# Kernel optimization log

Measured on AMD Instinct MI355X. Metric: run time of the kernel, lower is better.

The kernel has to match this reference:

```python
"""Hybrid parallel-branch decoder layer (Griffin-style gated merge) with two token mixers:
(A) LongNet-style dilated sliding-window attention with partial rotary and
(B) an S5-style complex-diagonal MIMO state-space layer, followed by a SwiGLU FFN
and a Gemma-3n-style gated per-layer input embedding. All mixing is causal.

Inputs:  x (BATCH, SEQ, D_MODEL) f32, p (DEPTH, BATCH, SEQ, 256) f32,
         positions (BATCH, SEQ) int32, plus per-layer parameters stacked on a DEPTH axis.
Output:  (BATCH, SEQ, D_MODEL).
"""
import math
import jax, jax.numpy as jnp
from jax import lax

D_MODEL = 1024
BATCH = 1
SEQ = 16384
DEPTH = 1

HEAD_DIM = 128
HEADS_PER_GROUP = 4
ATTN_GROUPS = ((128, 1), (512, 4), (2048, 16))
N_ATTN_GROUPS = len(ATTN_GROUPS)
ATTN_HEADS = HEADS_PER_GROUP * N_ATTN_GROUPS
ATTN_QK_WIDTH = ATTN_HEADS * HEAD_DIM
ATTN_OUT_WIDTH = HEADS_PER_GROUP * HEAD_DIM
BLOCK = 128
ROPE_THETA = 500000.0
ROPE_DIM = HEAD_DIM // 4
SSM_WIDTH = 512
SSM_GROUP = 16
SSM_GROUPS = SSM_WIDTH // SSM_GROUP
SSM_STATE = 64
DT_MIN = 0.001
DT_MAX = 0.1
D_FF = -(-8 * D_MODEL // (3 * 256)) * 256
PLE_DIM = 256
EPS = 1e-6
IN_WIDTH = 3 * ATTN_QK_WIDTH + SSM_WIDTH + 2 * D_MODEL


def rmsnorm(x, g):
    xf = x.astype(jnp.float32)
    y = xf * lax.rsqrt(jnp.mean(xf * xf, axis=-1, keepdims=True) + EPS)
    return (y * g.astype(jnp.float32)).astype(x.dtype)


def partial_rotary(x, positions):
    half = ROPE_DIM // 2
    inv_freq = ROPE_THETA ** (-jnp.arange(half, dtype=jnp.float32) * 2.0 / ROPE_DIM)
    ang = positions.astype(jnp.float32)[..., None] * inv_freq
    cos = jnp.cos(ang)[:, :, None, :]
    sin = jnp.sin(ang)[:, :, None, :]
    xr = x[..., :ROPE_DIM].astype(jnp.float32)
    x1, x2 = xr[..., :half], xr[..., half:]
    rot = jnp.concatenate([x1 * cos - x2 * sin, x2 * cos + x1 * sin], axis=-1).astype(x.dtype)
    return jnp.concatenate([rot, x[..., ROPE_DIM:]], axis=-1)


def dilated_band_attention(q, k, v, dilation, band):
    """Causal dilated window attention: query t attends to t - j*dilation, j = 0..band.
    Keys are gathered by stride by splitting the sequence into `dilation` residue
    subsequences; inside each subsequence this is a causal band of width `band`,
    computed over 128-query blocks with the previous + current key block.
    q, k, v: (B, S, H, Dh). Returns out (B, S, H, Dh) f32 and log-denominator (B, S, H) f32."""
    B, S, H, Dh = q.shape
    L = S // dilation
    Lp = -(-L // BLOCK) * BLOCK
    nb = Lp // BLOCK

    def to_sub(t):
        t = jnp.moveaxis(t.reshape(B, L, dilation, H, Dh), 2, 1)
        t = jnp.pad(t, ((0, 0), (0, 0), (0, Lp - L), (0, 0), (0, 0)))
        return t.reshape(B, dilation, nb, BLOCK, H, Dh)

    def with_prev(t):
        prev = jnp.pad(t, ((0, 0), (0, 0), (1, 0), (0, 0), (0, 0), (0, 0)))[:, :, :-1]
        return jnp.concatenate([prev, t], axis=3)

    def from_sub(t):
        rest = t.shape[4:]
        t = t.reshape((B, dilation, Lp) + rest)[:, :, :L]
        return jnp.moveaxis(t, 1, 2).reshape((B, S) + rest)

    qb = to_sub(q)
    kk = with_prev(to_sub(k))
    vv = with_prev(to_sub(v))
    scale = 1.0 / math.sqrt(Dh)
    s = jnp.einsum('brnqhd,brnkhd->brnhqk', qb, kk,
                   preferred_element_type=jnp.float32) * scale
    qi = jnp.arange(BLOCK)[:, None]
    kj = jnp.arange(2 * BLOCK)[None, :]
    rel = BLOCK + qi - kj
    in_band = (rel >= 0) & (rel <= band)
    not_first = (jnp.arange(nb) > 0)[:, None, None]
    valid = in_band[None] & (not_first | (kj >= BLOCK)[None])
    s = jnp.where(valid[None, None, :, None], s, -jnp.inf)
    m = jnp.max(s, axis=-1, keepdims=True)
    pexp = jnp.exp(s - m)
    den = jnp.sum(pexp, axis=-1, keepdims=True)
    o = jnp.einsum('brnhqk,brnkhd->brnqhd', pexp, vv.astype(jnp.float32))
    o = o / jnp.swapaxes(den[..., 0], -1, -2)[..., None]
    lse = jnp.swapaxes(m[..., 0] + jnp.log(den[..., 0]), -1, -2)
    return from_sub(o), from_sub(lse)


def _complex_affine_combine(e1, e2):
    a1r, a1i, b1r, b1i = e1
    a2r, a2i, b2r, b2i = e2
    ar = a1r * a2r - a1i * a2i
    ai = a1r * a2i + a1i * a2r
    br = a2r * b1r - a2i * b1i + b2r
    bi = a2r * b1i + a2i * b1r + b2i
    return (ar, ai, br, bi)


def s5_ssm(u, a_re, a_im, log_dt, b_re, b_im, c_re, c_im, d_skip):
    """u: (B, S, SSM_WIDTH). Each group of 16 channels drives one 64-dim complex diagonal
    state (ZOH discretisation, per-group step). Returns Re(C h) + D*u, (B, S, SSM_WIDTH)."""
    B, S, _ = u.shape
    uf = u.astype(jnp.float32).reshape(B, S, SSM_GROUPS, SSM_GROUP)
    dt = jnp.exp(log_dt.astype(jnp.float32))[:, None]
    lr = a_re.astype(jnp.float32)
    li = a_im.astype(jnp.float32)
    mag = jnp.exp(lr * dt)
    bar_re = mag * jnp.cos(li * dt)
    bar_im = mag * jnp.sin(li * dt)
    nr = bar_re - 1.0
    ni = bar_im
    den = lr * lr + li * li
    z_re = (nr * lr + ni * li) / den
    z_im = (ni * lr - nr * li) / den
    br_ = b_re.astype(jnp.float32)
    bi_ = b_im.astype(jnp.float32)
    bb_re = z_re[..., None] * br_ - z_im[..., None] * bi_
    bb_im = z_re[..., None] * bi_ + z_im[..., None] * br_
    bu_re = jnp.einsum('bsgc,gpc->bsgp', uf, bb_re)
    bu_im = jnp.einsum('bsgc,gpc->bsgp', uf, bb_im)
    ar = jnp.broadcast_to(bar_re, bu_re.shape)
    ai = jnp.broadcast_to(bar_im, bu_im.shape)
    _, _, h_re, h_im = lax.associative_scan(_complex_affine_combine, (ar, ai, bu_re, bu_im), axis=1)
    y = (jnp.einsum('bsgp,gcp->bsgc', h_re, c_re.astype(jnp.float32))
         - jnp.einsum('bsgp,gcp->bsgc', h_im, c_im.astype(jnp.float32))
         + d_skip.astype(jnp.float32) * uf)
    return y.reshape(B, S, SSM_WIDTH).astype(u.dtype)


def hybrid_layer(h, p_l, positions, g_mix, w_in, a_re, a_im, log_dt, b_re, b_im, c_re, c_im,
                 d_skip, w_attn_proj, w_glu_a, w_glu_b, w_out, g_ffn, w_ffn_gate, w_ffn_up,
                 w_ffn_down, w_ple_gate, w_ple_proj):
    B, S, _ = h.shape
    n = rmsnorm(h, g_mix)
    z = n @ w_in
    o0 = ATTN_QK_WIDTH
    q = z[..., 0:o0].reshape(B, S, ATTN_HEADS, HEAD_DIM)
    k = z[..., o0:2 * o0].reshape(B, S, ATTN_HEADS, HEAD_DIM)
    v = z[..., 2 * o0:3 * o0].reshape(B, S, ATTN_HEADS, HEAD_DIM)
    o1 = 3 * o0
    u = z[..., o1:o1 + SSM_WIDTH]
    o2 = o1 + SSM_WIDTH
    gate_attn = jax.nn.sigmoid(z[..., o2:o2 + D_MODEL])
    gate_ssm = jax.nn.sigmoid(z[..., o2 + D_MODEL:o2 + 2 * D_MODEL])

    q = partial_rotary(q, positions)
    k = partial_rotary(k, positions)
    outs = []
    lses = []
    for gi, (window, dilation) in enumerate(ATTN_GROUPS):
        hs = slice(gi * HEADS_PER_GROUP, (gi + 1) * HEADS_PER_GROUP)
        o_g, l_g = dilated_band_attention(q[:, :, hs], k[:, :, hs], v[:, :, hs],
                                          dilation, window // dilation)
        outs.append(o_g)
        lses.append(l_g)
    wts = jax.nn.softmax(jnp.stack(lses, axis=0), axis=0)
    attn = jnp.sum(wts[..., None] * jnp.stack(outs, axis=0), axis=0)
    attn_d = attn.reshape(B, S, ATTN_OUT_WIDTH).astype(h.dtype) @ w_attn_proj

    y = jax.nn.gelu(s5_ssm(u, a_re, a_im, log_dt, b_re, b_im, c_re, c_im, d_skip))
    ssm_d = (y @ w_glu_a) * jax.nn.sigmoid(y @ w_glu_b)

    h = h + (gate_attn * attn_d + gate_ssm * ssm_d) @ w_out

    n2 = rmsnorm(h, g_ffn)
    h = h + (jax.nn.silu(n2 @ w_ffn_gate) * (n2 @ w_ffn_up)) @ w_ffn_down

    h = h + jax.nn.sigmoid(h @ w_ple_gate) * (p_l.astype(h.dtype) @ w_ple_proj)
    return h


def setup_inputs(seed: int = 0) -> dict:
    key = jax.random.key(seed)
    ks = jax.random.split(key, 26)
    f32 = jnp.float32

    def nrm(k, shape, fan_in):
        return jax.random.normal(k, shape, f32) * (fan_in ** -0.5)

    x = jax.random.normal(ks[0], (BATCH, SEQ, D_MODEL), f32)
    p = jax.random.normal(ks[1], (DEPTH, BATCH, SEQ, PLE_DIM), f32)
    positions = jnp.broadcast_to(jnp.arange(SEQ, dtype=jnp.int32)[None, :], (BATCH, SEQ))
    g_mix = 1.0 + 0.05 * jax.random.normal(ks[2], (DEPTH, D_MODEL), f32)
    w_in = nrm(ks[3], (DEPTH, D_MODEL, IN_WIDTH), D_MODEL)
    a_re = -0.5 + 0.01 * jax.random.normal(ks[4], (DEPTH, SSM_GROUPS, SSM_STATE), f32)
    a_im = (jnp.pi * jnp.arange(SSM_STATE, dtype=f32)[None, None, :]
            + 0.01 * jax.random.normal(ks[5], (DEPTH, SSM_GROUPS, SSM_STATE), f32))
    log_dt = jax.random.uniform(ks[6], (DEPTH, SSM_GROUPS), f32,
                                minval=math.log(DT_MIN), maxval=math.log(DT_MAX))
    b_re = nrm(ks[7], (DEPTH, SSM_GROUPS, SSM_STATE, SSM_GROUP), 2 * SSM_GROUP)
    b_im = nrm(ks[8], (DEPTH, SSM_GROUPS, SSM_STATE, SSM_GROUP), 2 * SSM_GROUP)
    c_re = nrm(ks[9], (DEPTH, SSM_GROUPS, SSM_GROUP, SSM_STATE), SSM_STATE)
    c_im = nrm(ks[10], (DEPTH, SSM_GROUPS, SSM_GROUP, SSM_STATE), SSM_STATE)
    d_skip = jax.random.normal(ks[11], (DEPTH, SSM_GROUPS, SSM_GROUP), f32)
    w_attn_proj = nrm(ks[12], (DEPTH, ATTN_OUT_WIDTH, D_MODEL), ATTN_OUT_WIDTH)
    w_glu_a = nrm(ks[13], (DEPTH, SSM_WIDTH, D_MODEL), SSM_WIDTH)
    w_glu_b = nrm(ks[14], (DEPTH, SSM_WIDTH, D_MODEL), SSM_WIDTH)
    w_out = nrm(ks[15], (DEPTH, D_MODEL, D_MODEL), D_MODEL)
    g_ffn = 1.0 + 0.05 * jax.random.normal(ks[16], (DEPTH, D_MODEL), f32)
    w_ffn_gate = nrm(ks[17], (DEPTH, D_MODEL, D_FF), D_MODEL)
    w_ffn_up = nrm(ks[18], (DEPTH, D_MODEL, D_FF), D_MODEL)
    w_ffn_down = nrm(ks[19], (DEPTH, D_FF, D_MODEL), D_FF)
    w_ple_gate = nrm(ks[20], (DEPTH, D_MODEL, D_MODEL), D_MODEL)
    w_ple_proj = nrm(ks[21], (DEPTH, PLE_DIM, D_MODEL), PLE_DIM)
    g_final = 1.0 + 0.05 * jax.random.normal(ks[22], (D_MODEL,), f32)
    return {"x": x, "p": p, "positions": positions, "g_mix": g_mix, "w_in": w_in,
            "a_re": a_re, "a_im": a_im, "log_dt": log_dt, "b_re": b_re, "b_im": b_im,
            "c_re": c_re, "c_im": c_im, "d_skip": d_skip, "w_attn_proj": w_attn_proj,
            "w_glu_a": w_glu_a, "w_glu_b": w_glu_b, "w_out": w_out, "g_ffn": g_ffn,
            "w_ffn_gate": w_ffn_gate, "w_ffn_up": w_ffn_up, "w_ffn_down": w_ffn_down,
            "w_ple_gate": w_ple_gate, "w_ple_proj": w_ple_proj, "g_final": g_final}


def reference(x, p, positions, g_mix, w_in, a_re, a_im, log_dt, b_re, b_im, c_re, c_im, d_skip,
              w_attn_proj, w_glu_a, w_glu_b, w_out, g_ffn, w_ffn_gate, w_ffn_up, w_ffn_down,
              w_ple_gate, w_ple_proj, g_final):
    h = x
    for i in range(DEPTH):
        h = hybrid_layer(h, p[i], positions, g_mix[i], w_in[i], a_re[i], a_im[i], log_dt[i],
                         b_re[i], b_im[i], c_re[i], c_im[i], d_skip[i], w_attn_proj[i],
                         w_glu_a[i], w_glu_b[i], w_out[i], g_ffn[i], w_ffn_gate[i], w_ffn_up[i],
                         w_ffn_down[i], w_ple_gate[i], w_ple_proj[i])
    return rmsnorm(h, g_final)
```

## Files before the change

kernel.hip:

```cpp
#include <hip/hip_runtime.h>
#include <hip/hip_cooperative_groups.h>
#include <cstdio>
#include <cstdint>
#include <cmath>
namespace cg = cooperative_groups;
namespace pg8 {
#define PG8_LAS __attribute__((address_space(3)))
typedef unsigned short bf16_t;
typedef short bf16x8 __attribute__((ext_vector_type(8)));
typedef float f32x4 __attribute__((ext_vector_type(4)));
typedef unsigned u32x4 __attribute__((ext_vector_type(4)));
constexpr int BM = 256, BK = 64, HALF = 128, HTB = HALF * BK * 2  , STAGE_BYTES = 8 * HTB, NXCD = 8, WGM = 8;

__host__ __device__ __forceinline__ int lds_byte(int r, int c) { const int st = (r >> 4) * 2 + (c >> 5), rr = r & 15, cc = c & 31, ob = rr * 64 + cc * 2; return st * 1024 + (ob ^ (((ob >> 9) & 1) << 5)); }
__host__ __device__ __forceinline__ void stage_rc(int b, int& R, int& C) { const int st = b / 1024, sb = b % 1024, swz = sb ^ (((sb >> 9) & 1) << 5); R = (st >> 1) * 16 + swz / 64; C = (st & 1) * 32 + (swz % 64) / 2; }
__host__ __device__ __forceinline__ int perm32(int rho) { const int n = rho >> 4, i = rho & 15; return 8 * (i >> 2) + 4 * n + (i & 3); }

struct Unit { int pm, pn; };
struct Gemm { const bf16_t* A; const bf16_t* Bt; int M, N, K; };

struct StaticOrder {
    int nM, nN, nwg, G, c;
    __host__ __device__ void init(int M, int N, int G_, int c_) { nM = M / BM; nN = N / BM; nwg = nM * nN; G = G_; c = c_; }
    __host__ __device__ bool next(int i, Unit& u) const {
// ... 328 lines not shown

struct EpiGlu {
    static constexpr bool PERM = true, AFTER_DRAIN = false;
    const bf16* GS; bf16* MRG;
    __device__ __forceinline__ void operator()(const f32x4 (&acc)[2][2][4][2], const pg8::Unit& u, int wr, int wc, int fr, int fq) const {
        const int row0 = u.pm * 256 + wr * 64 + fr, f0 = u.pn * 128 + wc * 32 + 8 * fq;
#pragma unroll
        for (int ai = 0; ai < 2; ++ai)
#pragma unroll
            for (int m = 0; m < 4; ++m) {
                const size_t off = (size_t)(row0 + ai * 128 + m * 16) * D + f0;
                const v4u g = *(const v4u*)(GS + off);
                const float gv[8] = {bflo(g.x), bfhi(g.x), bflo(g.y), bfhi(g.y), bflo(g.z), bfhi(g.z), bflo(g.w), bfhi(g.w)};
                float o[8];
#pragma unroll
                for (int n = 0; n < 2; ++n)
#pragma unroll
                    for (int j = 0; j < 4; ++j) o[4 * n + j] = gv[4 * n + j] * acc[ai][0][m][n][j] * sigmoidf_(acc[ai][1][m][n][j]);
                v4u w; w.x = pkbf(o[0], o[1]); w.y = pkbf(o[2], o[3]); w.z = pkbf(o[4], o[5]); w.w = pkbf(o[6], o[7]);
                *(v4u*)(MRG + off) = w;
            }
    }
};
struct EpiProj {
    static constexpr bool PERM = true, AFTER_DRAIN = false;
    const bf16* GA; bf16* MRG;
    __device__ __forceinline__ void operator()(const f32x4 (&acc)[2][2][4][2], const pg8::Unit& u, int wr, int wc, int fr, int fq) const {
        const int row0 = u.pm * 256 + wr * 64 + fr, c0 = u.pn * 256 + wc * 32 + 8 * fq;
#pragma unroll
        for (int ai = 0; ai < 2; ++ai)
#pragma unroll
            for (int m = 0; m < 4; ++m)
#pragma unroll
                for (int bj = 0; bj < 2; ++bj) {
                    const size_t off = (size_t)(row0 + ai * 128 + m * 16) * D + c0 + bj * 128;
                    const v4u g = *(const v4u*)(GA + off), p = *(const v4u*)(MRG + off);
                    const float gv[8] = {bflo(g.x), bfhi(g.x), bflo(g.y), bfhi(g.y), bflo(g.z), bfhi(g.z), bflo(g.w), bfhi(g.w)};
                    const float pv[8] = {bflo(p.x), bfhi(p.x), bflo(p.y), bfhi(p.y), bflo(p.z), bfhi(p.z), bflo(p.w), bfhi(p.w)};
                    float o[8];
#pragma unroll
                    for (int n = 0; n < 2; ++n)
#pragma unroll
                        for (int j = 0; j < 4; ++j) o[4 * n + j] = gv[4 * n + j] * acc[ai][bj][m][n][j] + pv[4 * n + j];
                    v4u w; w.x = pkbf(o[0], o[1]); w.y = pkbf(o[2], o[3]); w.z = pkbf(o[4], o[5]); w.w = pkbf(o[6], o[7]);
                    *(v4u*)(MRG + off) = w;
                }
    }
};
struct EpiStore {
    static constexpr bool PERM = true, AFTER_DRAIN = false;
    bf16* O; int ldc;
    __device__ __forceinline__ void operator()(const f32x4 (&acc)[2][2][4][2], const pg8::Unit& u, int wr, int wc, int fr, int fq) const {
        const int row0 = u.pm * 256 + wr * 64 + fr, c0 = u.pn * 256 + wc * 32 + 8 * fq;
#pragma unroll
        for (int ai = 0; ai < 2; ++ai)
#pragma unroll
            for (int m = 0; m < 4; ++m)
#pragma unroll
                for (int bj = 0; bj < 2; ++bj) {
                    const f32x4 v0 = acc[ai][bj][m][0], v1 = acc[ai][bj][m][1];
                    v4u w; w.x = pkbf(v0[0], v0[1]); w.y = pkbf(v0[2], v0[3]); w.z = pkbf(v1[0], v1[1]); w.w = pkbf(v1[2], v1[3]);
                    *(v4u*)(O + (size_t)(row0 + ai * 128 + m * 16) * ldc + c0 + bj * 128) = w;
                }
    }
};
template <int MODE, bool WB, bool SSQ> struct EpiRes {
    static constexpr bool PERM = false, AFTER_DRAIN = false;
    const float* base; float* out; bf16* ob; float* ssq; const bf16* PP;
    __device__ __forceinline__ void operator()(const f32x4 (&acc)[2][2][4][2], const pg8::Unit& u, int wr, int wc, int fr, int fq) const {
        const int row0 = u.pm * 256 + wr * 64 + fr, c0 = u.pn * 256 + wc * 32 + 4 * fq;
#pragma unroll
        for (int ai = 0; ai < 2; ++ai)
#pragma unroll
            for (int m = 0; m < 4; ++m) {
                const int row = row0 + ai * 128 + m * 16; float sq = 0.f;
#pragma unroll
                for (int bj = 0; bj < 2; ++bj)
#pragma unroll
                    for (int n = 0; n < 2; ++n) {
                        const size_t off = (size_t)row * D + c0 + bj * 128 + n * 16;
                        f32x4 a = acc[ai][bj][m][n];
                        if (MODE == 1) { const v2u pw = *(const v2u*)(PP + off); a[0] = sigmoidf_(a[0]) * bflo(pw.x); a[1] = sigmoidf_(a[1]) * bfhi(pw.x); a[2] = sigmoidf_(a[2]) * bflo(pw.y); a[3] = sigmoidf_(a[3]) * bfhi(pw.y); }
                        const f32x4 h = *(const f32x4*)(base + off) + a;
                        *(f32x4*)(out + off) = h;
                        if (WB) { v2u w; w.x = pkbf(h[0], h[1]); w.y = pkbf(h[2], h[3]); *(v2u*)(ob + off) = w; }
                        if (SSQ) sq += (h[0] * h[0] + h[1] * h[1]) + (h[2] * h[2] + h[3] * h[3]);
                    }
                if (SSQ) { sq += __shfl_xor(sq, 16); sq += __shfl_xor(sq, 32); if (fq == 0) ssq[(size_t)row * 16 + u.pn * 4 + wc] = sq; }
                asm volatile("" ::: "memory");
            }
    }
};
struct EpiSwiglu {
    static constexpr bool PERM = true, AFTER_DRAIN = false;
    const float* ssq; bf16* ACT;
    __device__ __forceinline__ void operator()(const f32x4 (&acc)[2][2][4][2], const pg8::Unit& u, int wr, int wc, int fr, int fq) const {
        const int row0 = u.pm * 256 + wr * 64 + fr, f0 = u.pn * 128 + wc * 32 + 8 * fq;
#pragma unroll
        for (int ai = 0; ai < 2; ++ai)
#pragma unroll
            for (int m = 0; m < 4; ++m) {
                const int row = row0 + ai * 128 + m * 16;
                const f32x4* sp = (const f32x4*)(ssq + (size_t)row * 16);
                const f32x4 s0 = sp[0], s1 = sp[1], s2 = sp[2], s3 = sp[3];
                const float tot = ((s0.x + s0.y) + (s0.z + s0.w)) + ((s1.x + s1.y) + (s1.z + s1.w)) + ((s2.x + s2.y) + (s2.z + s2.w)) + ((s3.x + s3.y) + (s3.z + s3.w));
                const float rs = 1.0f / sqrtf(tot * (1.0f / D) + EPS);
                float o[8];
#pragma unroll
                for (int n = 0; n < 2; ++n)
#pragma unroll
                    for (int j = 0; j < 4; ++j) { const float g = acc[ai][0][m][n][j] * rs, uu = acc[ai][1][m][n][j] * rs; o[4 * n + j] = g * sigmoidf_(g) * uu; }
                v4u w; w.x = pkbf(o[0], o[1]); w.y = pkbf(o[2], o[3]); w.z = pkbf(o[4], o[5]); w.w = pkbf(o[6], o[7]);
                *(v4u*)(ACT + (size_t)row * DFF + f0) = w;
            }
    }
};

constexpr int KV_STRIDE = 272;
constexpr int V_LDS_OFF = 256 * KV_STRIDE;
__device__ __forceinline__ void attn_unit(LAS unsigned char* lds, bf16* Q, const bf16* K, const bf16* V, float* LSE, int unit, int tid, int wid, int lane) {
    const int grp = unit >> 9, hh = (unit >> 7) & 3, rn = unit & 127;
    const int dl = grp == 0 ? 1 : (grp == 1 ? 4 : 16);
    const int r = rn % dl, n = rn / dl;
    const int col0 = (grp * 4 + hh) * 128;
    __syncthreads();
    {
        const int ch = tid & 15, rw = tid >> 4;
        for (int p0 = (n == 0 ? 128 : 0); p0 < 256; p0 += 128) {
            v4u kv[4], vv[4];
#pragma unroll
            for (int q = 0; q < 4; ++q) { const int kk = p0 + 32 * q + rw; const size_t tok = (size_t)((n - 1) * 128 + kk) * dl + r;
                kv[q] = *(const v4u*)(K + tok * QKW + col0 + ch * 8); vv[q] = *(const v4u*)(V + tok * QKW + col0 + ch * 8); }
#pragma unroll
            for (int q = 0; q < 4; ++q) { const int kk = p0 + 32 * q + rw;
                *(LAS v4u*)(lds + kk * KV_STRIDE + ch * 16) = kv[q]; *(LAS v4u*)(lds + V_LDS_OFF + kk * KV_STRIDE + ch * 16) = vv[q]; }
        }
    }
    __syncthreads();
    const int l16 = lane & 15, g = lane >> 4;
    const int qi = 16 * wid + l16;
    const size_t tokq = (size_t)(n * 128 + qi) * dl + r;
    bf16* qp = Q + tokq * QKW + col0;
    bf16x8 qf[4];
#pragma unroll
    for (int ks = 0; ks < 4; ++ks) qf[ks] = *(const bf16x8*)(qp + 32 * ks + 8 * g);
    f32x4 st[9];
    float mx = -INFINITY;
#pragma unroll
    for (int i = 0; i < 9; ++i) {
        const int c = wid + i;
        st[i] = (f32x4){0.f, 0.f, 0.f, 0.f};
        if (c >= 8 || n > 0) {
            const LAS unsigned char* kp = lds + (16 * c + l16) * KV_STRIDE + 16 * g;
#pragma unroll
            for (int ks = 0; ks < 4; ++ks) { const bf16x8 kf = *(const LAS bf16x8*)(kp + 64 * ks); st[i] = __builtin_amdgcn_mfma_f32_16x16x32_bf16(kf, qf[ks], st[i], 0, 0, 0); }
#pragma unroll
            for (int rr = 0; rr < 4; ++rr) { const int kk = 16 * c + 4 * g + rr; const bool ok = kk < 128 ? (kk >= qi) : (kk - 128 <= qi); st[i][rr] = ok ? st[i][rr] : -INFINITY; mx = fmaxf(mx, st[i][rr]); }
        } else {
            st[i] = (f32x4){-INFINITY, -INFINITY, -INFINITY, -INFINITY};
        }
    }
    mx = fmaxf(mx, __shfl_xor(mx, 16)); mx = fmaxf(mx, __shfl_xor(mx, 32));
    float den = 0.f; s16x4 pb[9];
#pragma unroll
    for (int i = 0; i < 9; ++i) {
        float p[4];
#pragma unroll
        for (int rr = 0; rr < 4; ++rr) { p[rr] = __builtin_amdgcn_exp2f(st[i][rr] - mx); den += p[rr]; }
        v2u w; w.x = pkbf(p[0], p[1]); w.y = pkbf(p[2], p[3]);
        pb[i] = __builtin_bit_cast(s16x4, w);
    }
    den += __shfl_xor(den, 16); den += __shfl_xor(den, 32);
    f32x4 ot[8];
#pragma unroll
    for (int nt = 0; nt < 8; ++nt) ot[nt] = (f32x4){0.f, 0.f, 0.f, 0.f};
#pragma unroll
    for (int i = 0; i < 9; ++i) {
        const int c = wid + i;
        if (c >= 8 || n > 0) {
            const LAS unsigned char* vp = lds + V_LDS_OFF + (16 * c + 4 * g + (l16 >> 2)) * KV_STRIDE + 8 * (l16 & 3);
#pragma unroll
            for (int nt = 0; nt < 8; ++nt) {
                const s16x4 vf = __builtin_bit_cast(s16x4, __builtin_amdgcn_ds_read_tr16_b64_v4i16((LAS s16x4*)(vp + 32 * nt)));
                ot[nt] = __builtin_amdgcn_mfma_f32_16x16x16bf16_1k(vf, pb[i], ot[nt], 0, 0, 0);
            }
        }
    }
    const float inv = 1.0f / den;
#pragma unroll
    for (int nt = 0; nt < 8; ++nt) { v2u w; w.x = pkbf(ot[nt][0] * inv, ot[nt][1] * inv); w.y = pkbf(ot[nt][2] * inv, ot[nt][3] * inv); *(v2u*)(qp + 16 * nt + 4 * g) = w; }
    if (g == 0) LSE[((size_t)grp * M + tokq) * 4 + hh] = mx + __builtin_amdgcn_logf(den);
}

__device__ __forceinline__ void merge_rows(const bf16* Q, const float* LSE, bf16* ATT, int gw, int NGW, int lane) {
    const int hh = lane >> 4, ch = lane & 15;
    for (int t = gw; t < M; t += NGW) {
        const float l0 = LSE[((size_t)0 * M + t) * 4 + hh], l1 = LSE[((size_t)1 * M + t) * 4 + hh], l2 = LSE[((size_t)2 * M + t) * 4 + hh];
        const float mx = fmaxf(l0, fmaxf(l1, l2));
        float w0 = __builtin_amdgcn_exp2f(l0 - mx), w1 = __builtin_amdgcn_exp2f(l1 - mx), w2 = __builtin_amdgcn_exp2f(l2 - mx);
        const float inv = 1.0f / (w0 + w1 + w2); w0 *= inv; w1 *= inv; w2 *= inv;
        const bf16* qb = Q + (size_t)t * QKW + hh * 128 + ch * 8;
        const v4u a = *(const v4u*)qb, b = *(const v4u*)(qb + 512), c = *(const v4u*)(qb + 1024);
        v4u o;
        o.x = pkbf(w0 * bflo(a.x) + w1 * bflo(b.x) + w2 * bflo(c.x), w0 * bfhi(a.x) + w1 * bfhi(b.x) + w2 * bfhi(c.x));
        o.y = pkbf(w0 * bflo(a.y) + w1 * bflo(b.y) + w2 * bflo(c.y), w0 * bfhi(a.y) + w1 * bfhi(b.y) + w2 * bfhi(c.y));
        o.z = pkbf(w0 * bflo(a.z) + w1 * bflo(b.z) + w2 * bflo(c.z), w0 * bfhi(a.z) + w1 * bfhi(b.z) + w2 * bfhi(c.z));
        o.w = pkbf(w0 * bflo(a.w) + w1 * bflo(b.w) + w2 * bflo(c.w), w0 * bfhi(a.w) + w1 * bfhi(b.w) + w2 * bfhi(c.w));
        *(v4u*)(ATT + (size_t)t * 512 + hh * 128 + ch * 8) = o;
    }
}

constexpr int SCH = 128, NCH = M / SCH;
struct SsmLane { float ar, ai; float bbr[16], bbi[16]; };
__device__ __forceinline__ void ssm_params(const Ptrs& P, int g, int p, SsmLane& L) {
    const float dt = expf(P.in[7][g]);
    const float lr = P.in[5][g * 64 + p], li = P.in[6][g * 64 + p];
    const float mag = expf(lr * dt); float sn, cs; sincos_acc(li * dt, sn, cs);
    L.ar = mag * cs; L.ai = mag * sn;
    const float nr = L.ar - 1.0f, ni = L.ai, den = lr * lr + li * li;
    const float zr = (nr * lr + ni * li) / den, zi = (ni * lr - nr * li) / den;
    const f32x4* br = (const f32x4*)(P.in[8] + (size_t)(g * 64 + p) * 16); const f32x4* bi = (const f32x4*)(P.in[9] + (size_t)(g * 64 + p) * 16);
#pragma unroll
    for (int q = 0; q < 4; ++q) { const f32x4 a = br[q], b = bi[q];
#pragma unroll
        for (int j = 0; j < 4; ++j) { L.bbr[4 * q + j] = zr * a[j] - zi * b[j]; L.bbi[4 * q + j] = zr * b[j] + zi * a[j]; } }
}
__device__ __forceinline__ void ssm_load_u(const float* U, int t0, int g, LAS float* ul, int lane) {
#pragma unroll
    for (int it = 0; it < 8; ++it) { const int row = it * 16 + (lane >> 2), q = lane & 3;
        const f32x4 v = *(const f32x4*)(U + (size_t)(t0 + row) * SSMW + g * 16 + 4 * q); *(LAS f32x4*)(ul + row * 16 + 4 * q) = v; }
    LDS_WAIT();
}
__device__ __forceinline__ void ssm_step(const SsmLane& L, const LAS float* urow, float& hr, float& hi) {
    const LAS f32x4* u4 = (const LAS f32x4*)urow;
    float bre = 0.f, bim = 0.f;
#pragma unroll
    for (int q = 0; q < 4; ++q) { const f32x4 u = u4[q];
#pragma unroll
        for (int j = 0; j < 4; ++j) { bre = fmaf(u[j], L.bbr[4 * q + j], bre); bim = fmaf(u[j], L.bbi[4 * q + j], bim); } }
    const float nr = fmaf(L.ar, hr, fmaf(-L.ai, hi, bre)), ni = fmaf(L.ar, hi, fmaf(L.ai, hr, bim));
    hr = nr; hi = ni;
}
__device__ __forceinline__ void ssm_pass1(const Ptrs& P, const float* U, f32x2* E, LAS unsigned char* lds, int gw, int NGW, int wave, int lane) {
    LAS float* ul = (LAS float*)(lds + wave * 16384);
    for (int unit = gw; unit < NCH * 32; unit += NGW) {
        const int g = unit & 31, c = unit >> 5;
        SsmLane L; ssm_params(P, g, lane, L);
        ssm_load_u(U, c * SCH, g, ul, lane);
        float hr = 0.f, hi = 0.f;
#pragma unroll 4
        for (int t = 0; t < SCH; ++t) ssm_step(L, ul + t * 16, hr, hi);
        E[(size_t)(c * 32 + g) * 64 + lane] = (f32x2){hr, hi};
        LDS_WAIT();
    }
}
__device__ __forceinline__ float gelu_tanh(float x) {
    const float z = 0.7978845608028654f * (x + 0.044715f * x * x * x);
    const float e = __expf(2.0f * z);
    const float th = 1.0f - 2.0f * __builtin_amdgcn_rcpf(1.0f + e);
    return 0.5f * x * (1.0f + th);
}
__device__ __forceinline__ void ssm_pass3(const Ptrs& P, const float* U, const f32x2* E, bf16* Y, LAS unsigned char* lds, int gw, int NGW, int wave, int lane) {
    LAS float* ul = (LAS float*)(lds + wave * 16384);
    LAS unsigned char* hl = lds + wave * 16384 + 8192;
    const int l16 = lane & 15, g4 = lane >> 4;
    for (int unit = gw; unit < NCH * 32; unit += NGW) {
        const int g = unit & 31, c = unit >> 5;
        SsmLane L; ssm_params(P, g, lane, L);
        bf16x8 cf[4];
#pragma unroll
        for (int ks = 0; ks < 4; ++ks) {
            const f32x4 cr = *(const f32x4*)(P.in[10] + (size_t)(g * 16 + l16) * 64 + 16 * ks + 4 * g4), ci = *(const f32x4*)(P.in[11] + (size_t)(g * 16 + l16) * 64 + 16 * ks + 4 * g4);
            v4u w; w.x = pkbf(cr[0], -ci[0]); w.y = pkbf(cr[1], -ci[1]); w.z = pkbf(cr[2], -ci[2]); w.w = pkbf(cr[3], -ci[3]);
            cf[ks] = __builtin_bit_cast(bf16x8, w);
        }
        const f32x4 dsk = *(const f32x4*)(P.in[12] + g * 16 + 4 * g4);
        ssm_load_u(U, c * SCH, g, ul, lane);
        float pr = L.ar, pi = L.ai;
#pragma unroll
        for (int s = 0; s < 7; ++s) { const float a = pr * pr - pi * pi, b = 2.0f * pr * pi; pr = a; pi = b; }
        float hr = 0.f, hi = 0.f;
        { int cc = 0;
          for (; cc + 8 <= c; cc += 8) { f32x2 e[8];
#pragma unroll
              for (int j = 0; j < 8; ++j) e[j] = E[(size_t)((cc + j) * 32 + g) * 64 + lane];
#pragma unroll
              for (int j = 0; j < 8; ++j) { const float nr = fmaf(pr, hr, fmaf(-pi, hi, e[j].x)), ni = fmaf(pr, hi, fmaf(pi, hr, e[j].y)); hr = nr; hi = ni; } }
          for (; cc < c; ++cc) { const f32x2 e = E[(size_t)(cc * 32 + g) * 64 + lane]; const float nr = fmaf(pr, hr, fmaf(-pi, hi, e.x)), ni = fmaf(pr, hi, fmaf(pi, hr, e.y)); hr = nr; hi = ni; } }
        for (int tb = 0; tb < SCH; tb += 16) {
#pragma unroll 4
            for (int tt = 0; tt < 16; ++tt) { ssm_step(L, ul + (tb + tt) * 16, hr, hi); *(LAS unsigned*)(hl + tt * 272 + lane * 4) = pkbf(hr, hi); }
            LDS_WAIT();
            f32x4 acc = {0.f, 0.f, 0.f, 0.f};
#pragma unroll
            for (int ks = 0; ks < 4; ++ks) { const bf16x8 hb = *(const LAS bf16x8*)(hl + l16 * 272 + 64 * ks + 16 * g4); acc = __builtin_amdgcn_mfma_f32_16x16x32_bf16(cf[ks], hb, acc, 0, 0, 0); }
            const f32x4 uu = *(const LAS f32x4*)(ul + (tb + l16) * 16 + 4 * g4);
            v2u w; w.x = pkbf(gelu_tanh(acc[0] + dsk[0] * uu[0]), gelu_tanh(acc[1] + dsk[1] * uu[1])); w.y = pkbf(gelu_tanh(acc[2] + dsk[2] * uu[2]), gelu_tanh(acc[3] + dsk[3] * uu[3]));
            *(v2u*)(Y + (size_t)(c * SCH + tb + l16) * SSMW + g * 16 + 4 * g4) = w;
            LDS_WAIT();
        }
    }
}

__global__ void __launch_bounds__(NTHR, 2) mk_fwd(Args args) {
    extern __shared__ __attribute__((aligned(16))) unsigned char lds_raw[];
    LAS unsigned char* lds = (LAS unsigned char*)lds_raw;
    cg::grid_group grid = cg::this_grid();
    const int tid = threadIdx.x, lane = tid & 63, wave = __builtin_amdgcn_readfirstlane(tid >> 6);
    const int G = gridDim.x, bid = blockIdx.x;
    const int gw = bid * NWAVES + wave, NGW = G * NWAVES, gtid = bid * NTHR + tid, GT = G * NTHR;
    const Args& P = args;
    const int lo = args.ph_lo, hi = args.ph_hi;
#ifndef PHMASK
#define PHMASK 0xFFFF
#endif
#define IN(k) (((PHMASK >> (k)) & 1) && lo <= (k) && (k) < hi)
#define SEAM(k) do { if (IN(k) && IN((k) + 1)) grid.sync(); } while (0)
#define Qb ((bf16*)(args.ws + WS_Q))
#define Kb ((bf16*)(args.ws + WS_K))
#define Vb ((bf16*)(args.ws + WS_V))
#define GA ((bf16*)(args.ws + WS_GA))
#define GS ((bf16*)(args.ws + WS_GS))
#define Ub ((float*)((unsigned char*)args.out + DO_U))
#define XB ((bf16*)((unsigned char*)args.out + DO_XB))
#define ATT ((bf16*)((unsigned char*)args.out + DO_ATT))
#define Yb ((bf16*)((unsigned char*)args.out + DO_Y))
#define LSE ((float*)(args.ws + WS_LSE))
#define SE ((f32x2*)(args.ws + WS_SSME))
#define MRG ((bf16*)(args.ws + WS_MRG))
#define PB ((bf16*)(args.ws + WS_PB))
#define PP ((bf16*)(args.ws + WS_PP))
#define H1B ((bf16*)(args.ws + WS_H1B))
#define ACT ((bf16*)(args.ws + WS_ACT))
#define H2B ((bf16*)(args.ws + WS_H2B))
#define ssq1 ((float*)(args.ws + WS_SSQ1))
#define ssq3 ((float*)(args.ws + WS_SSQ3))
    if (IN(0)) { p0_prologue(P, lds, gw, NGW, wave, lane, gtid, GT); }
    SEAM(0);
    if (IN(1)) {
        pg8::Gemm g{XB, (const bf16*)(args.ws + WS_WIN), M, INW, D}; pg8::StaticOrder S; S.init(M, INW, G, bid);
        EpiIn E{Qb, Kb, Vb, GA, GS, Ub, (const float*)(args.ws + WS_RS1), (const f32x4*)(args.ws + WS_ROPE)};
        pg8::gemm_phase<EpiIn, pg8::StaticOrder, true, true>(lds, g, S, E);
    }
    SEAM(1);
    if (IN(2)) {
        for (int unit = bid; unit < 1536; unit += G) attn_unit(lds, Qb, Kb, Vb, LSE, unit, tid, wave, lane);
        __syncthreads();
        ssm_pass1(P, Ub, SE, lds, gw, NGW, wave, lane);
    }
    SEAM(2);
    if (IN(3)) {
        merge_rows(Qb, LSE, ATT, gw, NGW, lane);
        ssm_pass3(P, Ub, SE, Yb, lds, gw, NGW, wave, lane);
        __syncthreads();
    }
    SEAM(3);
    if (IN(4)) {
        for (int m = gw; m < M; m += NGW) { const f32x4 v = *((const f32x4*)(P.in[1] + (size_t)m * PLE) + lane); v2u w; w.x = pkbf(v.x, v.y); w.y = pkbf(v.z, v.w); *((v2u*)(PB + (size_t)m * PLE) + lane) = w; }
        asm volatile("s_waitcnt vmcnt(0)" ::: "memory"); __syncthreads();
        pg8::Gemm g{Yb, (const bf16*)(args.ws + WS_WGLU), M, 2048, 512}; pg8::StaticOrder S; S.init(M, 2048, G, bid);
        EpiGlu E{GS, MRG};
        pg8::gemm_phase<EpiGlu, pg8::StaticOrder, true, true>(lds, g, S, E);
    }
    SEAM(4);
    if (IN(5)) {
        pg8::Gemm g{ATT, (const bf16*)(args.ws + WS_WPROJ), M, D, 512}; pg8::StaticOrder S; S.init(M, D, G, bid);
        EpiProj E{GA, MRG};
        pg8::gemm_phase<EpiProj, pg8::StaticOrder, true, true>(lds, g, S, E);
    }
    SEAM(5);
    if (IN(6)) {
        {
            pg8::Gemm g{MRG, (const bf16*)(args.ws + WS_WOUT), M, D, D}; pg8::StaticOrder S; S.init(M, D, G, bid);
            EpiRes<0, true, true> E{P.in[0], P.out, H1B, ssq1, nullptr};
            pg8::gemm_phase<EpiRes<0, true, true>, pg8::StaticOrder, true, true>(lds, g, S, E);
        }
    }
    if (IN(7)) {
        {
            int kple = PLE; asm volatile("" : "+s"(kple));
            pg8::Gemm g{PB, (const bf16*)(args.ws + WS_WPLEP), M, D, kple}; pg8::StaticOrder S; S.init(M, D, G, bid);
            EpiStore E{PP, D};
            pg8::gemm_phase<EpiStore, pg8::StaticOrder, true, true>(lds, g, S, E);
        }
    }
    SEAM(7);
    if (IN(8)) {
        pg8::Gemm g{H1B, (const bf16*)(args.ws + WS_WGU), M, 2 * DFF, D}; pg8::StaticOrder S; S.init(M, 2 * DFF, G, bid);
        EpiSwiglu E{ssq1, ACT};
        pg8::gemm_phase<EpiSwiglu, pg8::StaticOrder, true, true>(lds, g, S, E);
    }
    SEAM(8);
    if (IN(9)) {
        pg8::Gemm g{ACT, (const bf16*)(args.ws + WS_WDOWN), M, D, DFF}; pg8::StaticOrder S; S.init(M, D, G, bid);
        EpiRes<0, true, false> E{P.out, P.out, H2B, nullptr, nullptr};
        pg8::gemm_phase<EpiRes<0, true, false>, pg8::StaticOrder, true, true>(lds, g, S, E);
    }
    SEAM(9);
    if (IN(10)) {
        pg8::Gemm g{H2B, (const bf16*)(args.ws + WS_WPLEG), M, D, D}; pg8::StaticOrder S; S.init(M, D, G, bid);
        EpiRes<1, false, true> E{P.out, P.out, nullptr, ssq3, PP};
        pg8::gemm_phase<EpiRes<1, false, true>, pg8::StaticOrder, true, true>(lds, g, S, E);
    }
    SEAM(10);
    if (IN(11)) {
        const f32x4* gf = (const f32x4*)P.in[23];
        for (int m = gw; m < M; m += NGW) {
            const f32x4* sp = (const f32x4*)(ssq3 + (size_t)m * 16);
            const f32x4 s0 = sp[0], s1 = sp[1], s2 = sp[2], s3 = sp[3];
            const float tot = ((s0.x + s0.y) + (s0.z + s0.w)) + ((s1.x + s1.y) + (s1.z + s1.w)) + ((s2.x + s2.y) + (s2.z + s2.w)) + ((s3.x + s3.y) + (s3.z + s3.w));
            const float rs = 1.0f / sqrtf(tot * (1.0f / D) + EPS);
            f32x4* o = (f32x4*)(P.out + (size_t)m * D) + lane;
#pragma unroll
            for (int j = 0; j < 4; ++j) { const f32x4 h = o[64 * j]; o[64 * j] = h * rs * gf[64 * j + lane]; }
        }
    }
#undef IN
#undef SEAM
}

extern "C" void kernel_launch(void* const* d_in, const int* in_sizes, int n_in, void* d_out, int out_size, void* d_ws, size_t ws_size, hipStream_t stream) {
    static int grid = 0;
    if (grid == 0) {
        if (n_in != 24 || out_size != M * D || ws_size < WS_END) { fprintf(stderr, "kernel_launch: unexpected shapes (n_in %d out %d ws %zu)\n", n_in, out_size, ws_size); grid = -1; return; }
        int dev = 0, cus = 0, per_cu = 0;
        hipGetDevice(&dev); hipDeviceGetAttribute(&cus, hipDeviceAttributeMultiprocessorCount, dev);
        hipFuncSetAttribute((const void*)mk_fwd, hipFuncAttributeMaxDynamicSharedMemorySize, LDS_BYTES);
        if (hipOccupancyMaxActiveBlocksPerMultiprocessor(&per_cu, (const void*)mk_fwd, NTHR, LDS_BYTES) != hipSuccess || per_cu < 1) per_cu = 1;
        (void)hipGetLastError();
        grid = cus * per_cu;
    }
    if (grid < 0) return;
    Args a{};
    for (int i = 0; i < 24; ++i) a.in[i] = (const float*)d_in[i];
    a.out = (float*)d_out; a.ws = (unsigned char*)d_ws;
#if MK_LAUNCHES == 1
    a.ph_lo = 0; a.ph_hi = NPH;
    void* kargs[] = {&a};
    hipError_t e = hipLaunchCooperativeKernel((const void*)mk_fwd, dim3(grid), dim3(NTHR), kargs, LDS_BYTES, stream);
    if (e != hipSuccess) fprintf(stderr, "cooperative launch failed: %s (grid %d)\n", hipGetErrorString(e), grid);
#else
    for (int ph = 0; ph < NPH; ++ph) { a.ph_lo = ph; a.ph_hi = ph + 1; hipLaunchKernelGGL(mk_fwd, dim3(grid), dim3(NTHR), LDS_BYTES, stream, a); }
#endif
}
```

Before: 1.273 ms.

## Replace cooperative grid.sync with hierarchical per-XCD atomic barrier between phases

Adds a two-level software grid barrier. Blocks first count arrivals per XCD (read from a hardware register), then one leader per XCD synchronizes at a top-level counter, and waiters spin on a generation word with sleep and a timeout escape. Phase seams after the first use this barrier in place of cg grid.sync, aiming to cut cross-die atomic traffic and barrier latency. It adds a per-launch memset of the barrier area, depends on workspace offset WS_BAR not overlapping other buffers, and carries correctness risk from the relaxed atomics and the timeout break.

```diff
diff --git a/kernel.hip b/kernel.hip
--- a/kernel.hip
+++ b/kernel.hip
@@ -654,6 +654,76 @@
     }
 }
 
+#define RLX_AGENT __ATOMIC_RELAXED, __HIP_MEMORY_SCOPE_AGENT
+#define XB_TMO      128
+#define XB_XCNT(j)  (256  + 64 * (j))
+#define XB_XSUB(j)  (1280 + 64 * (j))
+#define XB_XGEN(j)  (2304 + 64 * (j))
+#define XB_TOP      3328
+#define XB_TOPGEN   3392
+#define XCD_BAR_WORDS 3456
+#define XB_SPIN_CAP (1u << 18)
+
+__device__ __forceinline__ unsigned xb_ld(unsigned* p)              { return __hip_atomic_load(p, __ATOMIC_RELAXED, __HIP_MEMORY_SCOPE_AGENT); }
+__device__ __forceinline__ unsigned xb_add(unsigned* p, unsigned v) { return __hip_atomic_fetch_add(p, v, __ATOMIC_RELAXED, __HIP_MEMORY_SCOPE_AGENT); }
+__device__ __forceinline__ unsigned xb_xcc_id() { return (unsigned)__builtin_amdgcn_s_getreg((3 << 11) | 20) & 0xFu; }
+#define XB_SPIN(cond, bar) do { unsigned _sp = 0; while (cond) { __builtin_amdgcn_s_sleep(1); \
+    if ((++_sp & 255u) == 0u) { if (xb_ld(&(bar)[XB_TMO])) break; if (_sp > XB_SPIN_CAP) { atomicAdd(&(bar)[XB_TMO], 1u); break; } } } } while (0)
+
+struct XcdBarrier {
+    unsigned* bar; unsigned x;
+    volatile LAS unsigned* st;
+};
+
+__device__ __forceinline__ XcdBarrier xcd_barrier_post(unsigned* bar, volatile LAS unsigned* st) {
+    XcdBarrier b; b.bar = bar; b.x = xb_xcc_id(); b.st = st;
+    if (threadIdx.x == 0) (void)xb_add(&bar[XB_XCNT(b.x)], 1u);
+    return b;
+}
+__device__ __forceinline__ void xcd_barrier_complete(unsigned* bar, unsigned x, unsigned& nloc, unsigned& nx) {
+    const unsigned G = gridDim.x * gridDim.y * gridDim.z;
+    unsigned sum, cnt, mine, sp = 0u;
+    for (;;) {
+        sum = 0u; cnt = 0u; mine = 0u;
+#pragma unroll
+        for (unsigned j = 0; j < 16; ++j) { const unsigned c = xb_ld(&bar[XB_XCNT(j)]); sum += c; cnt += (c > 0u) ? 1u : 0u; mine = (j == x) ? c : mine; }
+        if (sum == G) break;
+        __builtin_amdgcn_s_sleep(1);
+        if ((++sp & 255u) == 0u) { if (xb_ld(&bar[XB_TMO])) break; if (sp > XB_SPIN_CAP) { atomicAdd(&bar[XB_TMO], 1u); break; } }
+    }
+    nloc = mine > 0u ? mine : 1u; nx = cnt > 0u ? cnt : 1u;
+}
+
+__device__ __forceinline__ void xcd_barrier(const XcdBarrier& b) {
+    asm volatile("s_waitcnt vmcnt(0)" ::: "memory");
+    __syncthreads();
+    if (threadIdx.x == 0) {
+        unsigned* bar = b.bar;
+        __builtin_amdgcn_s_waitcnt(0);
+        unsigned nloc = b.st[0], nx = b.st[1];
+        if (nloc == 0u) { xcd_barrier_complete(bar, b.x, nloc, nx); b.st[0] = nloc; b.st[1] = nx; }
+        const unsigned old = xb_add(&bar[XB_XSUB(b.x)], 1u);
+        const unsigned gen = old / nloc;
+        if (old + 1u == (gen + 1u) * nloc) {
+            __builtin_amdgcn_fence(__ATOMIC_RELEASE, "agent");
+            asm volatile("s_waitcnt vmcnt(0)" ::: "memory");
+            const unsigned og = xb_add(&bar[XB_TOP], 1u);
+            const unsigned tg = og / nx;
+            if (og + 1u == (tg + 1u) * nx) xb_add(&bar[XB_TOPGEN], 1u);
+            else XB_SPIN(xb_ld(&bar[XB_TOPGEN]) == tg, bar);
+            __builtin_amdgcn_fence(__ATOMIC_ACQUIRE, "agent");
+            xb_add(&bar[XB_XGEN(b.x)], 1u);
+            asm volatile("s_waitcnt vmcnt(0)" ::: "memory");
+        } else {
+            XB_SPIN(xb_ld(&bar[XB_XGEN(b.x)]) == gen, bar);
+            __builtin_amdgcn_fence(__ATOMIC_ACQUIRE, "agent");
+            asm volatile("s_waitcnt vmcnt(0)" ::: "memory");
+        }
+    }
+    __syncthreads();
+}
+
+constexpr size_t WS_BAR = 65536; constexpr int LDS_MISC_OFF = 143360;
 __global__ void __launch_bounds__(NTHR, 2) mk_fwd(Args args) {
     extern __shared__ __attribute__((aligned(16))) unsigned char lds_raw[];
     LAS unsigned char* lds = (LAS unsigned char*)lds_raw;
@@ -663,11 +733,16 @@
     const int gw = bid * NWAVES + wave, NGW = G * NWAVES, gtid = bid * NTHR + tid, GT = G * NTHR;
     const Args& P = args;
     const int lo = args.ph_lo, hi = args.ph_hi;
+    volatile LAS unsigned* MISC = (volatile LAS unsigned*)(lds + LDS_MISC_OFF);
+    if (tid < 16) MISC[tid] = 0u;
+    __syncthreads();
+    XcdBarrier bar; bar.bar = (unsigned*)(args.ws + WS_BAR); bar.x = 0; bar.st = nullptr;
+    if (hi - lo > 1) bar = xcd_barrier_post((unsigned*)(args.ws + WS_BAR), MISC + 8);
 #ifndef PHMASK
 #define PHMASK 0xFFFF
 #endif
 #define IN(k) (((PHMASK >> (k)) & 1) && lo <= (k) && (k) < hi)
-#define SEAM(k) do { if (IN(k) && IN((k) + 1)) grid.sync(); } while (0)
+#define SEAM(k) do { if (IN(k) && IN((k) + 1)) { if ((k) == 0) grid.sync(); else xcd_barrier(bar); } } while (0)
 #define Qb ((bf16*)(args.ws + WS_Q))
 #define Kb ((bf16*)(args.ws + WS_K))
 #define Vb ((bf16*)(args.ws + WS_V))
@@ -787,6 +862,7 @@
     for (int i = 0; i < 24; ++i) a.in[i] = (const float*)d_in[i];
     a.out = (float*)d_out; a.ws = (unsigned char*)d_ws;
 #if MK_LAUNCHES == 1
+    (void)hipMemsetAsync((unsigned char*)d_ws + WS_BAR, 0, 16384, stream);
     a.ph_lo = 0; a.ph_hi = NPH;
     void* kargs[] = {&a};
     hipError_t e = hipLaunchCooperativeKernel((const void*)mk_fwd, dim3(grid), dim3(NTHR), kargs, LDS_BYTES, stream);
```

New measurement: 1.097 ms. 13.9% less time.
